# Kernel optimization log

Measured on AMD Instinct MI355X. Metric: run time of the kernel, lower is better.

Reference implementation:

```python
import math
import jax, jax.numpy as jnp
from jax import lax

D_MODEL = 1024
BATCH = 4
SEQ = 4096
DEPTH = 2

D_MIX = D_MODEL
RET_WIDTH = D_MIX // 4
SSM_WIDTH = D_MIX // 4
ATT_WIDTH = D_MIX // 2
RET_DK = 64
RET_DV = 64
RET_HEADS = RET_WIDTH // RET_DV
RET_CHUNK = 128
SSM_CPG = 16
SSM_GROUPS = SSM_WIDTH // SSM_CPG
SSM_STATE = 64
ATT_HEAD_DIM = 64
ATT_HEADS = ATT_WIDTH // ATT_HEAD_DIM
ATT_KV_HEADS = 2
ATT_GQ = ATT_HEADS // ATT_KV_HEADS
KV_WIDTH = ATT_KV_HEADS * ATT_HEAD_DIM
ATT_WINDOW = 128
ATT_BLOCK = 128
D_IN = 4 * RET_WIDTH + SSM_WIDTH + ATT_WIDTH + 2 * KV_WIDTH
N_EXPERTS = 16
EXPERT_FF = 2 * D_MODEL
EC_FACTOR = 2
DEEPNORM_ALPHA = (2.0 * DEPTH) ** 0.25
DEEPNORM_BETA = (8.0 * DEPTH) ** -0.25
LN_EPS = 1e-5
NEG_INF = -1e30


def _split_points():
    sizes = (RET_WIDTH, RET_WIDTH, RET_WIDTH, RET_WIDTH, SSM_WIDTH, ATT_WIDTH, KV_WIDTH, KV_WIDTH)
    points, acc = [], 0
    for s in sizes[:-1]:
        acc += s
        points.append(acc)
    return points


def layer_norm(x, g, b):
    xf = x.astype(jnp.float32)
    mu = jnp.mean(xf, axis=-1, keepdims=True)
    var = jnp.mean(jnp.square(xf - mu), axis=-1, keepdims=True)
    y = (xf - mu) * lax.rsqrt(var + LN_EPS) * g.astype(jnp.float32) + b.astype(jnp.float32)
    return y.astype(x.dtype)


def retention(q, k, v, g, theta):
    f32 = jnp.float32
    bsz, seq, _ = q.shape
    nc = seq // RET_CHUNK
    log_gamma = jax.nn.log_sigmoid(theta.astype(f32))
    lg_f, lg_b = log_gamma[0], log_gamma[1]
    shp = (bsz, nc, RET_CHUNK, RET_HEADS, RET_DK)
    qc = q.astype(f32).reshape(shp)
    kc = k.astype(f32).reshape(shp) * RET_DK ** -0.5
    vc = v.astype(f32).reshape(bsz, nc, RET_CHUNK, RET_HEADS, RET_DV)
    pos = jnp.arange(RET_CHUNK, dtype=f32)
    dist = pos[:, None] - pos[None, :]
    adist = jnp.abs(dist)
    dmat = jnp.where(dist >= 0, jnp.exp(lg_f[:, None, None] * adist),
                     jnp.exp(lg_b[:, None, None] * adist))
    scores = jnp.einsum('bcihd,bcjhd->bchij', qc, kc) * dmat
    inner = jnp.einsum('bchij,bcjhe->bcihe', scores, vc)
    w_f = jnp.exp(lg_f[None, :] * (RET_CHUNK - 1 - pos)[:, None])
    w_b = jnp.exp(lg_b[None, :] * pos[:, None])
    kv_f = jnp.einsum('bcjhd,bcjhe->cbhde', kc * w_f[:, :, None], vc)
    kv_b = jnp.einsum('bcjhd,bcjhe->cbhde', kc * w_b[:, :, None], vc)
    dec_f = jnp.exp(lg_f * RET_CHUNK)[None, :, None, None]
    dec_b = jnp.exp(lg_b * RET_CHUNK)[None, :, None, None]
    zero = jnp.zeros((bsz, RET_HEADS, RET_DK, RET_DV), f32)
    _, state_f = lax.scan(lambda s, kv: (dec_f * s + kv, s), zero, kv_f)
    _, state_b = lax.scan(lambda s, kv: (dec_b * s + kv, s), zero, kv_b, reverse=True)
    q_f = qc * jnp.exp(lg_f[None, :] * (pos + 1.0)[:, None])[:, :, None]
    q_b = qc * jnp.exp(lg_b[None, :] * (RET_CHUNK - pos)[:, None])[:, :, None]
    out = (inner + jnp.einsum('bcihd,cbhde->bcihe', q_f, state_f)
           + jnp.einsum('bcihd,cbhde->bcihe', q_b, state_b))
    mu = jnp.mean(out, axis=-1, keepdims=True)
    var = jnp.mean(jnp.square(out - mu), axis=-1, keepdims=True)
    out = ((out - mu) * lax.rsqrt(var + LN_EPS)).reshape(bsz, seq, RET_WIDTH)
    return (jax.nn.silu(g.astype(f32)) * out).astype(q.dtype)


def _ssm_combine(e1, e2):
    a1, b1 = e1
    a2, b2 = e2
    return a2 * a1, a2 * b1 + b2


def s5_mixer(u, lam_re, lam_im, log_step, b_re, b_im, c_re, c_im, d, w_glu, b_glu):
    f32 = jnp.float32
    bsz, seq, _ = u.shape
    lam = lax.complex(lam_re.astype(f32), lam_im.astype(f32))
    step = jnp.exp(log_step.astype(f32))[..., None]
    lam_bar = jnp.exp(lam * step)
    b = lax.complex(b_re.astype(f32), b_im.astype(f32))
    b_bar = ((lam_bar - 1.0) / lam)[..., None] * b[None]
    uf = u.astype(f32)
    ug = uf.reshape(bsz, seq, SSM_GROUPS, SSM_CPG).astype(jnp.complex64)
    bu = jnp.einsum('blgc,rgpc->rblgp', ug, b_bar)
    bu = jnp.stack([bu[0], bu[1][:, ::-1]])
    a = jnp.broadcast_to(lam_bar[:, None, None], bu.shape)
    _, states = lax.associative_scan(_ssm_combine, (a, bu), axis=2)
    states = jnp.stack([states[0], states[1][:, ::-1]])
    c = lax.complex(c_re.astype(f32), c_im.astype(f32))
    y = jnp.einsum('rgcp,rblgp->blgc', c, states).real.reshape(bsz, seq, SSM_WIDTH)
    y = jax.nn.gelu(y + d.astype(f32) * uf)
    gate = jax.nn.sigmoid(y @ w_glu.astype(f32) + b_glu.astype(f32))
    return (y * gate).astype(u.dtype)


def window_sink_attention(q, k, v, sink):
    f32 = jnp.float32
    bsz, seq, _ = q.shape
    nc = seq // ATT_BLOCK
    qb = q.reshape(bsz, nc, ATT_BLOCK, ATT_KV_HEADS, ATT_GQ, ATT_HEAD_DIM) * ATT_HEAD_DIM ** -0.5
    pad = ((0, 0), (1, 1), (0, 0), (0, 0), (0, 0))
    kp = jnp.pad(k.reshape(bsz, nc, ATT_BLOCK, ATT_KV_HEADS, ATT_HEAD_DIM), pad)
    vp = jnp.pad(v.reshape(bsz, nc, ATT_BLOCK, ATT_KV_HEADS, ATT_HEAD_DIM), pad)
    kb = jnp.concatenate([kp[:, :-2], kp[:, 1:-1], kp[:, 2:]], axis=2)
    vb = jnp.concatenate([vp[:, :-2], vp[:, 1:-1], vp[:, 2:]], axis=2)
    scores = jnp.einsum('bcqkgd,bcskd->bckgqs', qb, kb).astype(f32)
    span = jnp.arange(3 * ATT_BLOCK)
    rel = span[None, :] - ATT_BLOCK - jnp.arange(ATT_BLOCK)[:, None]
    spos = jnp.arange(nc)[:, None] * ATT_BLOCK - ATT_BLOCK + span[None, :]
    valid = (jnp.abs(rel) <= ATT_WINDOW)[None] & ((spos >= 0) & (spos < seq))[:, None, :]
    slopes = jnp.exp2(-8.0 * jnp.arange(1, ATT_HEADS + 1, dtype=f32) / ATT_HEADS)
    slopes = slopes.reshape(ATT_KV_HEADS, ATT_GQ)[None, None, :, :, None, None]
    scores = scores - slopes * jnp.abs(rel).astype(f32)
    scores = jnp.where(valid[None, :, None, None], scores, NEG_INF)
    sink_f = sink.astype(f32).reshape(ATT_KV_HEADS, ATT_GQ)[None, None, :, :, None, None]
    m = jnp.maximum(jnp.max(scores, axis=-1, keepdims=True), sink_f)
    p = jnp.exp(scores - m)
    denom = jnp.sum(p, axis=-1, keepdims=True) + jnp.exp(sink_f - m)
    probs = (p / denom).astype(v.dtype)
    out = jnp.einsum('bckgqs,bcskd->bcqkgd', probs, vb)
    return out.reshape(bsz, seq, ATT_WIDTH)


def expert_choice_ffn(x, router_w, w_gate, w_up, w_down):
    bsz, seq, _ = x.shape
    cap = EC_FACTOR * seq // N_EXPERTS
    logits = jnp.einsum('bld,de->ble', x, router_w).astype(jnp.float32)
    aff = jax.nn.softmax(logits, axis=-1)
    gates, idx = lax.top_k(jnp.swapaxes(aff, 1, 2), cap)
    bidx = jnp.arange(bsz)[:, None, None]
    xs = x[bidx, idx]
    hdn = jax.nn.silu(jnp.einsum('becd,edf->becf', xs, w_gate)) * jnp.einsum('becd,edf->becf', xs, w_up)
    out = jnp.einsum('becf,efd->becd', hdn, w_down) * gates[..., None]
    return jnp.zeros_like(x).at[bidx, idx].add(out.astype(x.dtype))


def setup_inputs(seed: int = 0) -> dict:
    key = jax.random.key(seed)
    ks = jax.random.split(key, 26)
    f32 = jnp.float32

    def nrm(k, shape, scale):
        return scale * jax.random.normal(k, shape, f32)

    x = nrm(ks[0], (BATCH, SEQ, D_MODEL), 1.0)
    ln_in_g = 1.0 + nrm(ks[1], (D_MODEL,), 0.02)
    ln_in_b = nrm(ks[2], (D_MODEL,), 0.02)
    col_scale = jnp.concatenate([
        jnp.ones((2 * RET_WIDTH,), f32), jnp.full((RET_WIDTH,), DEEPNORM_BETA, f32),
        jnp.ones((RET_WIDTH + SSM_WIDTH + ATT_WIDTH + KV_WIDTH,), f32),
        jnp.full((KV_WIDTH,), DEEPNORM_BETA, f32)])
    w_in = nrm(ks[3], (DEPTH, D_MODEL, D_IN), D_MODEL ** -0.5) * col_scale
    p_decay = 1.0 - jnp.exp2(-5.0 - jnp.arange(RET_HEADS, dtype=f32))
    ret_theta = jnp.log(p_decay / (1.0 - p_decay))[None, None, :] + nrm(ks[4], (DEPTH, 2, RET_HEADS), 0.05)
    ssm_lambda_re = -0.5 + nrm(ks[5], (DEPTH, 2, SSM_GROUPS, SSM_STATE), 0.01)
    ssm_lambda_im = jnp.pi * jnp.arange(SSM_STATE, dtype=f32) + nrm(ks[6], (DEPTH, 2, SSM_GROUPS, SSM_STATE), 0.01)
    ssm_log_step = jax.random.uniform(ks[7], (DEPTH, 2, SSM_GROUPS), f32, math.log(1e-3), math.log(1e-1))
    ssm_b_re = nrm(ks[8], (DEPTH, SSM_GROUPS, SSM_STATE, SSM_CPG), (2.0 * SSM_CPG) ** -0.5)
    ssm_b_im = nrm(ks[9], (DEPTH, SSM_GROUPS, SSM_STATE, SSM_CPG), (2.0 * SSM_CPG) ** -0.5)
    ssm_c_re = nrm(ks[10], (DEPTH, 2, SSM_GROUPS, SSM_CPG, SSM_STATE), (4.0 * SSM_STATE) ** -0.5)
    ssm_c_im = nrm(ks[11], (DEPTH, 2, SSM_GROUPS, SSM_CPG, SSM_STATE), (4.0 * SSM_STATE) ** -0.5)
    ssm_d = nrm(ks[12], (DEPTH, SSM_WIDTH), 1.0)
    ssm_w_glu = nrm(ks[13], (DEPTH, SSM_WIDTH, SSM_WIDTH), SSM_WIDTH ** -0.5)
    ssm_b_glu = nrm(ks[14], (DEPTH, SSM_WIDTH), 0.02)
    attn_sink = nrm(ks[15], (DEPTH, ATT_HEADS), 1.0)
    w_out = nrm(ks[16], (DEPTH, D_MIX, D_MODEL), D_MIX ** -0.5 * DEEPNORM_BETA)
    ln1_g = 1.0 + nrm(ks[17], (DEPTH, D_MODEL), 0.02)
    ln1_b = nrm(ks[18], (DEPTH, D_MODEL), 0.02)
    router_w = nrm(ks[19], (DEPTH, D_MODEL, N_EXPERTS), D_MODEL ** -0.5)
    exp_w_gate = nrm(ks[20], (DEPTH, N_EXPERTS, D_MODEL, EXPERT_FF), D_MODEL ** -0.5)
    exp_w_up = nrm(ks[21], (DEPTH, N_EXPERTS, D_MODEL, EXPERT_FF), D_MODEL ** -0.5 * DEEPNORM_BETA)
    exp_w_down = nrm(ks[22], (DEPTH, N_EXPERTS, EXPERT_FF, D_MODEL), EXPERT_FF ** -0.5 * DEEPNORM_BETA)
    ln2_g = 1.0 + nrm(ks[23], (DEPTH, D_MODEL), 0.02)
    ln2_b = nrm(ks[24], (DEPTH, D_MODEL), 0.02)
    return {"x": x, "ln_in_g": ln_in_g, "ln_in_b": ln_in_b, "w_in": w_in, "ret_theta": ret_theta,
            "ssm_lambda_re": ssm_lambda_re, "ssm_lambda_im": ssm_lambda_im, "ssm_log_step": ssm_log_step,
            "ssm_b_re": ssm_b_re, "ssm_b_im": ssm_b_im, "ssm_c_re": ssm_c_re, "ssm_c_im": ssm_c_im,
            "ssm_d": ssm_d, "ssm_w_glu": ssm_w_glu, "ssm_b_glu": ssm_b_glu, "attn_sink": attn_sink,
            "w_out": w_out, "ln1_g": ln1_g, "ln1_b": ln1_b, "router_w": router_w,
            "exp_w_gate": exp_w_gate, "exp_w_up": exp_w_up, "exp_w_down": exp_w_down,
            "ln2_g": ln2_g, "ln2_b": ln2_b}


def reference(x, ln_in_g, ln_in_b, w_in, ret_theta, ssm_lambda_re, ssm_lambda_im, ssm_log_step,
              ssm_b_re, ssm_b_im, ssm_c_re, ssm_c_im, ssm_d, ssm_w_glu, ssm_b_glu, attn_sink,
              w_out, ln1_g, ln1_b, router_w, exp_w_gate, exp_w_up, exp_w_down, ln2_g, ln2_b):
# ... rest of the reference not shown
```

## Files before the change

### kernel.hip

```cpp
#include <hip/hip_runtime.h>
#include <hip/hip_cooperative_groups.h>
#include <cstdio>
#include <cstdint>
namespace cg = cooperative_groups;
namespace pg8 {
#define PG8_LAS __attribute__((address_space(3)))
typedef unsigned short bf16_t;
typedef short bf16x8 __attribute__((ext_vector_type(8)));
typedef float f32x4 __attribute__((ext_vector_type(4)));
typedef unsigned u32x4 __attribute__((ext_vector_type(4)));
constexpr int BM = 256, BK = 64, HALF = 128, HTB = HALF * BK * 2  , STAGE_BYTES = 8 * HTB, NXCD = 8, WGM = 8;

__host__ __device__ __forceinline__ int lds_byte(int r, int c) { const int st = (r >> 4) * 2 + (c >> 5), rr = r & 15, cc = c & 31, ob = rr * 64 + cc * 2; return st * 1024 + (ob ^ (((ob >> 9) & 1) << 5)); }
__host__ __device__ __forceinline__ void stage_rc(int b, int& R, int& C) { const int st = b / 1024, sb = b % 1024, swz = sb ^ (((sb >> 9) & 1) << 5); R = (st >> 1) * 16 + swz / 64; C = (st & 1) * 32 + (swz % 64) / 2; }
__host__ __device__ __forceinline__ int perm32(int rho) { const int n = rho >> 4, i = rho & 15; return 8 * (i >> 2) + 4 * n + (i & 3); }

struct Unit { int pm, pn; };
struct Gemm { const bf16_t* A; const bf16_t* Bt; int M, N, K; };

struct StaticOrder {
    int nM, nN, nwg, G, c;
    __host__ __device__ void init(int M, int N, int G_, int c_) { nM = M / BM; nN = N / BM; nwg = nM * nN; G = G_; c = c_; }
    __host__ __device__ bool next(int i, Unit& u) const {
        const long L = (long)i * G + c; if (L >= nwg) return false;
// ... 438 lines not shown
        const LAS bf16_t* vbase = Vt + fr * VS + qt * 16 + fq * 4;
#pragma unroll
        for (int i = 0; i < 17; ++i) {
            const int kt = qt + i;
            const LAS bf16_t* kp = kbase + i * (16 * 72);
            f32x4 acc = {0.f, 0.f, 0.f, 0.f};
            acc = mfma16(*(const LAS bf16x8*)kp, qa0, acc); acc = mfma16(*(const LAS bf16x8*)(kp + 32), qa1, acc);
            const float pblk = ((kt < 8) ? lo_ok : ((kt >= 16) ? hi_ok : true)) ? 0.f : -1e30f;
            const float base = slope_l * (float)(16 * i - 128);
#pragma unroll
            for (int j = 0; j < 4; ++j) {
                float t = (i < 8) ? (base + sd[j]) : ((i > 8) ? -(base + sd[j]) : -fabsf(sd[j]));
                if (i == 0) t += plo[j];
                if (i == 16) t += phi[j];
                const float v = fmaf(acc[j], 0.125f, t + pblk);
                acc[j] = v; mx = fmaxf(mx, v);
            }
            s[i] = acc;
        }
        mx = fmaxf(mx, __shfl_xor(mx, 16)); mx = fmaxf(mx, __shfl_xor(mx, 32));
        float sum = 0.f;
#pragma unroll
        for (int i = 0; i < 17; ++i)
#pragma unroll
            for (int j = 0; j < 4; ++j) { const float p = __expf(s[i][j] - mx); s[i][j] = p; sum += p; }
        s[17] = (f32x4){0.f, 0.f, 0.f, 0.f};
        sum += __shfl_xor(sum, 16); sum += __shfl_xor(sum, 32);
        const float inv = 1.f / (sum + __expf(sinkv - mx));
        f32x4 o[4];
#pragma unroll
        for (int dt = 0; dt < 4; ++dt) o[dt] = (f32x4){0.f, 0.f, 0.f, 0.f};
#pragma unroll
        for (int kk = 0; kk < 9; ++kk) {
            const bf16x8 pb = pack8(s[2 * kk], s[2 * kk + 1]);
#pragma unroll
            for (int dt = 0; dt < 4; ++dt) {
                const LAS bf16_t* vp = vbase + dt * (16 * VS) + kk * 32;
                o[dt] = mfma16(cat8(*(const LAS bf16x4*)vp, *(const LAS bf16x4*)(vp + 16)), pb, o[dt]);
            }
        }
        bf16_t* op = mix + tok * DM + 512 + hq * 64 + fq * 4;
#pragma unroll
        for (int dt = 0; dt < 4; ++dt) { u32x2 wv; wv.x = pk2(o[dt][0] * inv, o[dt][1] * inv); wv.y = pk2(o[dt][2] * inv, o[dt][3] * inv); *(u32x2*)(op + dt * 16) = wv; }
    }
    __syncthreads();
}

__device__ __forceinline__ float log_sigmoid(float t) { return -log1pf(__expf(-t)); }
__device__ __forceinline__ void retkv_item(int item, const bf16_t* __restrict__ proj, float* __restrict__ kvf, float* __restrict__ kvb, const float* __restrict__ theta, LAS unsigned char* lds, int tid) {
    const int h = item & 3, c = (item >> 2) & 31, b = item >> 7;
    const float lgf = log_sigmoid(theta[h]), lgb = log_sigmoid(theta[4 + h]);
    LAS bf16_t* KTf = (LAS bf16_t*)lds; LAS bf16_t* KTb = KTf + 64 * 136; LAS bf16_t* VT = KTb + 64 * 136;
#pragma unroll
    for (int i = 0; i < 2; ++i) {
        const int id = tid + NTHR * i, j = id >> 3, ch = id & 7;
        const bf16_t* rowp = proj + (size_t)(b * SEQ + c * 128 + j) * DIN;
        const u32x4 kr = *(const u32x4*)(rowp + 256 + h * 64 + ch * 8), vr = *(const u32x4*)(rowp + 512 + h * 64 + ch * 8);
        const float wf = __expf(lgf * (float)(127 - j)) * 0.125f, wb = __expf(lgb * (float)j) * 0.125f;
        const int o = (ch * 8) * 136 + j;
        KTf[o + 0 * 136] = (bf16_t)f2bf(bflo(kr.x) * wf); KTf[o + 1 * 136] = (bf16_t)f2bf(bfhi(kr.x) * wf); KTf[o + 2 * 136] = (bf16_t)f2bf(bflo(kr.y) * wf); KTf[o + 3 * 136] = (bf16_t)f2bf(bfhi(kr.y) * wf);
        KTf[o + 4 * 136] = (bf16_t)f2bf(bflo(kr.z) * wf); KTf[o + 5 * 136] = (bf16_t)f2bf(bfhi(kr.z) * wf); KTf[o + 6 * 136] = (bf16_t)f2bf(bflo(kr.w) * wf); KTf[o + 7 * 136] = (bf16_t)f2bf(bfhi(kr.w) * wf);
        KTb[o + 0 * 136] = (bf16_t)f2bf(bflo(kr.x) * wb); KTb[o + 1 * 136] = (bf16_t)f2bf(bfhi(kr.x) * wb); KTb[o + 2 * 136] = (bf16_t)f2bf(bflo(kr.y) * wb); KTb[o + 3 * 136] = (bf16_t)f2bf(bfhi(kr.y) * wb);
        KTb[o + 4 * 136] = (bf16_t)f2bf(bflo(kr.z) * wb); KTb[o + 5 * 136] = (bf16_t)f2bf(bfhi(kr.z) * wb); KTb[o + 6 * 136] = (bf16_t)f2bf(bflo(kr.w) * wb); KTb[o + 7 * 136] = (bf16_t)f2bf(bfhi(kr.w) * wb);
        VT[o + 0 * 136] = (bf16_t)(vr.x & 0xffffu); VT[o + 1 * 136] = (bf16_t)(vr.x >> 16); VT[o + 2 * 136] = (bf16_t)(vr.y & 0xffffu); VT[o + 3 * 136] = (bf16_t)(vr.y >> 16);
        VT[o + 4 * 136] = (bf16_t)(vr.z & 0xffffu); VT[o + 5 * 136] = (bf16_t)(vr.z >> 16); VT[o + 6 * 136] = (bf16_t)(vr.w & 0xffffu); VT[o + 7 * 136] = (bf16_t)(vr.w >> 16);
    }
    __syncthreads();
    const int lane = tid & 63, w = tid >> 6, fr = lane & 15, fq = lane >> 4;
    const size_t obase = (size_t)((b * 32 + c) * 4 + h) * 4096;
#pragma unroll
    for (int i = 0; i < 4; ++i) {
        const int job = w * 4 + i, dirb = job >> 4, et = (job >> 2) & 3, dt = job & 3;
        const LAS bf16_t* ap = VT + (et * 16 + fr) * 136 + fq * 8;
        const LAS bf16_t* bp = (dirb ? KTb : KTf) + (dt * 16 + fr) * 136 + fq * 8;
        f32x4 acc = {0.f, 0.f, 0.f, 0.f};
#pragma unroll
        for (int ks = 0; ks < 4; ++ks) acc = mfma16(*(const LAS bf16x8*)(ap + ks * 32), *(const LAS bf16x8*)(bp + ks * 32), acc);
        float* op = (dirb ? kvb : kvf) + obase + (et * 16 + fq * 4) * 64 + dt * 16 + fr;
        op[0] = acc[0]; op[64] = acc[1]; op[128] = acc[2]; op[192] = acc[3];
    }
    __syncthreads();
}
__device__ __forceinline__ void retout_item(int item, const bf16_t* __restrict__ proj, const float* __restrict__ stf, const float* __restrict__ stb, bf16_t* __restrict__ mix, const float* __restrict__ theta, LAS unsigned char* lds, int tid) {
    const int h = item & 3, c = (item >> 2) & 31, b = item >> 7;
    const float lgf = log_sigmoid(theta[h]), lgb = log_sigmoid(theta[4 + h]);
    LAS bf16_t* Qs = (LAS bf16_t*)lds; LAS bf16_t* Ks = Qs + 128 * 72; LAS bf16_t* VT = Ks + 128 * 72; LAS bf16_t* SFt = VT + 64 * 136; LAS bf16_t* SBt = SFt + 64 * 72;
#pragma unroll
    for (int i = 0; i < 2; ++i) {
        const int id = tid + NTHR * i, j = id >> 3, ch = id & 7;
        const bf16_t* rowp = proj + (size_t)(b * SEQ + c * 128 + j) * DIN;
        const u32x4 qr = *(const u32x4*)(rowp + h * 64 + ch * 8), kr = *(const u32x4*)(rowp + 256 + h * 64 + ch * 8), vr = *(const u32x4*)(rowp + 512 + h * 64 + ch * 8);
        *(LAS u32x4*)(Qs + j * 72 + ch * 8) = qr; *(LAS u32x4*)(Ks + j * 72 + ch * 8) = kr;
        const int o = (ch * 8) * 136 + j;
        VT[o + 0 * 136] = (bf16_t)(vr.x & 0xffffu); VT[o + 1 * 136] = (bf16_t)(vr.x >> 16); VT[o + 2 * 136] = (bf16_t)(vr.y & 0xffffu); VT[o + 3 * 136] = (bf16_t)(vr.y >> 16);
        VT[o + 4 * 136] = (bf16_t)(vr.z & 0xffffu); VT[o + 5 * 136] = (bf16_t)(vr.z >> 16); VT[o + 6 * 136] = (bf16_t)(vr.w & 0xffffu); VT[o + 7 * 136] = (bf16_t)(vr.w >> 16);
    }
    const size_t sbase = (size_t)((b * 32 + c) * 4 + h) * 4096;
#pragma unroll
    for (int i = 0; i < 8; ++i) { const int id = tid + NTHR * i, e = id >> 6, d = id & 63; SFt[e * 72 + d] = (bf16_t)f2bf(stf[sbase + id]); SBt[e * 72 + d] = (bf16_t)f2bf(stb[sbase + id]); }
    __syncthreads();
    const int lane = tid & 63, it = tid >> 6, fr = lane & 15, fq = lane >> 4;
    const int ipos = it * 16 + fr;
    const LAS bf16_t* qp = Qs + ipos * 72 + fq * 8;
    const bf16x8 qb0 = *(const LAS bf16x8*)qp, qb1 = *(const LAS bf16x8*)(qp + 32);
    f32x4 st[8];
#pragma unroll
    for (int jt = 0; jt < 8; ++jt) {
        const LAS bf16_t* kp = Ks + (jt * 16 + fr) * 72 + fq * 8;
        f32x4 acc = {0.f, 0.f, 0.f, 0.f};
        acc = mfma16(*(const LAS bf16x8*)kp, qb0, acc); acc = mfma16(*(const LAS bf16x8*)(kp + 32), qb1, acc);
#pragma unroll
        for (int jj = 0; jj < 4; ++jj) { const int dij = ipos - (jt * 16 + fq * 4 + jj); const float dec = dij >= 0 ? __expf(lgf * (float)dij) : __expf(lgb * (float)(-dij)); acc[jj] *= 0.125f * dec; }
        st[jt] = acc;
    }
    f32x4 o[4], ff[4], fb[4];
#pragma unroll
    for (int et = 0; et < 4; ++et) { o[et] = (f32x4){0.f, 0.f, 0.f, 0.f}; ff[et] = o[et]; fb[et] = o[et]; }
#pragma unroll
    for (int kk = 0; kk < 4; ++kk) {
        const bf16x8 pb = pack8(st[2 * kk], st[2 * kk + 1]);
#pragma unroll
        for (int et = 0; et < 4; ++et) { const LAS bf16_t* vp = VT + (et * 16 + fr) * 136 + kk * 32 + fq * 4; o[et] = mfma16(cat8(*(const LAS bf16x4*)vp, *(const LAS bf16x4*)(vp + 16)), pb, o[et]); }
    }
#pragma unroll
    for (int et = 0; et < 4; ++et) {
        const LAS bf16_t* fp = SFt + (et * 16 + fr) * 72 + fq * 8; const LAS bf16_t* bp = SBt + (et * 16 + fr) * 72 + fq * 8;
        ff[et] = mfma16(*(const LAS bf16x8*)fp, qb0, ff[et]); ff[et] = mfma16(*(const LAS bf16x8*)(fp + 32), qb1, ff[et]);
        fb[et] = mfma16(*(const LAS bf16x8*)bp, qb0, fb[et]); fb[et] = mfma16(*(const LAS bf16x8*)(bp + 32), qb1, fb[et]);
    }
    const float cf = __expf(lgf * (float)(ipos + 1)), cb = __expf(lgb * (float)(128 - ipos));
    float s = 0.f;
#pragma unroll
    for (int et = 0; et < 4; ++et) { o[et] = o[et] + ff[et] * cf + fb[et] * cb; s += (o[et][0] + o[et][1]) + (o[et][2] + o[et][3]); }
    s += __shfl_xor(s, 16); s += __shfl_xor(s, 32);
    const float mean = s * (1.f / 64.f); float s2 = 0.f;
#pragma unroll
    for (int et = 0; et < 4; ++et) { o[et] = o[et] - mean; s2 += (o[et][0] * o[et][0] + o[et][1] * o[et][1]) + (o[et][2] * o[et][2] + o[et][3] * o[et][3]); }
    s2 += __shfl_xor(s2, 16); s2 += __shfl_xor(s2, 32);
    const float rstd = 1.f / sqrtf(s2 * (1.f / 64.f) + LN_EPS);
    const size_t tok = (size_t)b * SEQ + c * 128 + ipos;
    const bf16_t* gp = proj + tok * DIN + 768 + h * 64 + fq * 4;
    bf16_t* op = mix + tok * DM + h * 64 + fq * 4;
#pragma unroll
    for (int et = 0; et < 4; ++et) {
        const u32x2 gr = *(const u32x2*)(gp + et * 16);
        const float g0 = bflo(gr.x), g1 = bfhi(gr.x), g2 = bflo(gr.y), g3 = bfhi(gr.y);
        const float y0 = o[et][0] * rstd * (g0 / (1.f + __expf(-g0))), y1 = o[et][1] * rstd * (g1 / (1.f + __expf(-g1)));
        const float y2 = o[et][2] * rstd * (g2 / (1.f + __expf(-g2))), y3 = o[et][3] * rstd * (g3 / (1.f + __expf(-g3)));
        u32x2 wv; wv.x = pk2(y0, y1); wv.y = pk2(y2, y3); *(u32x2*)(op + et * 16) = wv;
    }
    __syncthreads();
}

__device__ __forceinline__ void s5_load_u(const bf16_t* __restrict__ proj, int b, int ch, LAS bf16_t* U, int tid) {
#pragma unroll
    for (int i = 0; i < 2; ++i) { const int id = tid + NTHR * i, s = id >> 5, c8 = id & 31;
        *(LAS u32x4*)(U + s * 256 + c8 * 8) = *(const u32x4*)(proj + (size_t)(b * SEQ + ch * S5T + s) * DIN + 1024 + c8 * 8); }
}
__device__ __forceinline__ void s5_bu_tiles(const LAS bf16_t* U, const bf16_t* __restrict__ BT  , LAS bf16_t* X, int XS, int qd, int w, int fr, int fq) {
    const int wg = w >> 1, mt = w & 1, g = qd * 4 + wg;
    bf16x8 uf = {0, 0, 0, 0, 0, 0, 0, 0};
    if (fq < 2) uf = *(const LAS bf16x8*)(U + (mt * 16 + fr) * 256 + g * 16 + fq * 8);
    const bf16_t* btp = BT + (size_t)(g * 256 + fr) * 32 + fq * 8;
    LAS bf16_t* xp = X + (mt * 16 + fr) * XS + wg * 256 + fq * 4;
    bf16x8 bf[16];
#pragma unroll
    for (int nt = 0; nt < 16; ++nt) bf[nt] = *(const bf16x8*)(btp + nt * 16 * 32);
#pragma unroll
    for (int nt = 0; nt < 16; ++nt) {
        f32x4 acc = {0.f, 0.f, 0.f, 0.f};
        acc = mfma16(bf[nt], uf, acc);
        u32x2 wv; wv.x = pk2(acc[0], acc[1]); wv.y = pk2(acc[2], acc[3]);
        *(LAS u32x2*)(xp + nt * 16) = wv;
    }
}

template <bool WRITE>
__device__ __forceinline__ void s5_recur(LAS bf16_t* xq, int XS, int r, float lr_, float li_, float& xr, float& xi) {
    unsigned bw[32];
#pragma unroll
    for (int k = 0; k < 32; ++k) bw[k] = *(const LAS unsigned*)(xq + k * XS);
    if (r == 0) {
#pragma unroll
        for (int s = 0; s < 32; ++s) {
            const float nr = fmaf(lr_, xr, fmaf(-li_, xi, bflo(bw[s]))), ni = fmaf(lr_, xi, fmaf(li_, xr, bfhi(bw[s])));
            xr = nr; xi = ni;
            if (WRITE) *(LAS unsigned*)(xq + s * XS) = pk2(xr, xi);
        }
    } else {
#pragma unroll
        for (int s = 31; s >= 0; --s) {
            const float nr = fmaf(lr_, xr, fmaf(-li_, xi, bflo(bw[s]))), ni = fmaf(lr_, xi, fmaf(li_, xr, bfhi(bw[s])));
            xr = nr; xi = ni;
            if (WRITE) *(LAS unsigned*)(xq + s * XS) = pk2(xr, xi);
        }
    }
}
__device__ __forceinline__ void s5e_item(int item, const bf16_t* __restrict__ proj, const float* __restrict__ tab  , const bf16_t* __restrict__ BT,
                                         float* __restrict__ E, LAS unsigned char* lds, int tid) {
    const int ch = item & (S5NCH - 1), b = item / S5NCH;
    constexpr int XS = 1032;
    LAS bf16_t* U = (LAS bf16_t*)lds;
    LAS bf16_t* X = (LAS bf16_t*)(lds + 16384);
    s5_load_u(proj, b, ch, U, tid);
    __syncthreads();
    const int gl = tid >> 7, r = (tid >> 6) & 1, p = tid & 63;
    const int lane = tid & 63, w = tid >> 6, fr = lane & 15, fq = lane >> 4;
#pragma unroll 1
    for (int qd = 0; qd < 4; ++qd) {
        const int g = qd * 4 + gl;
        const f32x4 t0 = *(const f32x4*)(tab + (size_t)((r * 16 + g) * 64 + p) * 8);
        s5_bu_tiles(U, BT, X, XS, qd, w, fr, fq);
        __syncthreads();
        float xr = 0.f, xi = 0.f;
        s5_recur<false>(X + gl * 256 + r * 128 + p * 2, XS, r, t0[0], t0[1], xr, xi);
        float2 ev; ev.x = xr; ev.y = xi;
        ((float2*)E)[(size_t)(((b * S5NCH + ch) * 16 + g) * 2 + r) * 64 + p] = ev;
        __syncthreads();
    }
}
__device__ __forceinline__ void s5out_item(int item, const bf16_t* __restrict__ proj, const float* __restrict__ tab, const bf16_t* __restrict__ BT,
                                           const bf16_t* __restrict__ CT  , const float* __restrict__ dvec, const bf16_t* __restrict__ wgluT, const float* __restrict__ bglu,
                                           const float* __restrict__ CIN, bf16_t* __restrict__ mix, LAS unsigned char* lds, int tid) {
    const int ch = item & (S5NCH - 1), b = item / S5NCH;
    constexpr int XS = 1032, YS = 264;
    LAS bf16_t* U = (LAS bf16_t*)lds;
    LAS bf16_t* X = (LAS bf16_t*)(lds + 16384);
    LAS bf16_t* Y = (LAS bf16_t*)(lds + 16384 + 66048);
    s5_load_u(proj, b, ch, U, tid);
    const int gl = tid >> 7, r = (tid >> 6) & 1, p = tid & 63;
    const int lane = tid & 63, w = tid >> 6, fr = lane & 15, fq = lane >> 4;
    const int wg = w >> 1, mt = w & 1;
    __syncthreads();
#pragma unroll 1
    for (int qd = 0; qd < 4; ++qd) {
        const int g = qd * 4 + gl, gq = qd * 4 + wg;
        const f32x4 t0 = *(const f32x4*)(tab + (size_t)((r * 16 + g) * 64 + p) * 8);
        const float2 cin = ((const float2*)CIN)[(size_t)(((b * S5NCH + ch) * 16 + g) * 2 + r) * 64 + p];
        bf16x8 cf[8];
#pragma unroll
        for (int ks = 0; ks < 8; ++ks) cf[ks] = *(const bf16x8*)(CT + (size_t)(gq * 16 + fr) * 256 + ks * 32 + fq * 8);
        s5_bu_tiles(U, BT, X, XS, qd, w, fr, fq);
        __syncthreads();
        float xr = cin.x, xi = cin.y;
        s5_recur<true>(X + gl * 256 + r * 128 + p * 2, XS, r, t0[0], t0[1], xr, xi);
        __syncthreads();
        {
            const LAS bf16_t* xp = X + (mt * 16 + fr) * XS + wg * 256 + fq * 8;
            f32x4 acc = {0.f, 0.f, 0.f, 0.f};
#pragma unroll
            for (int ks = 0; ks < 8; ++ks) acc = mfma16(cf[ks], *(const LAS bf16x8*)(xp + ks * 32), acc);
            const int s = mt * 16 + fr, chn = gq * 16 + fq * 4;
            const f32x4 dv = *(const f32x4*)(dvec + chn);
            const u32x2 uw = *(const LAS u32x2*)(U + s * 256 + chn);
            const float uu[4] = {bflo(uw.x), bfhi(uw.x), bflo(uw.y), bfhi(uw.y)};
            float gl4[4];
#pragma unroll
            for (int jj = 0; jj < 4; ++jj) {
                const float yv = acc[jj] + dv[jj] * uu[jj];
                const float t = 0.7978845608028654f * (yv + 0.044715f * yv * yv * yv);
                gl4[jj] = yv * (1.f - 1.f / (1.f + __expf(2.f * t)));
            }
            u32x2 yw; yw.x = pk2(gl4[0], gl4[1]); yw.y = pk2(gl4[2], gl4[3]);
            *(LAS u32x2*)(Y + s * YS + chn) = yw;
        }
        __syncthreads();
    }
    {
        bf16x8 yf[8];
#pragma unroll
        for (int ks = 0; ks < 8; ++ks) yf[ks] = *(const LAS bf16x8*)(Y + (mt * 16 + fr) * YS + ks * 32 + fq * 8);
        const int s = mt * 16 + fr;
        bf16_t* orow = mix + (size_t)(b * SEQ + ch * S5T + s) * DM + 256;
#pragma unroll
        for (int i = 0; i < 4; ++i) {
            const int nt = (w >> 1) * 4 + i;
            const bf16_t* ap = wgluT + (size_t)(nt * 16 + fr) * 256 + fq * 8;
            f32x4 acc = {0.f, 0.f, 0.f, 0.f};
#pragma unroll
            for (int ks = 0; ks < 8; ++ks) acc = mfma16(*(const bf16x8*)(ap + ks * 32), yf[ks], acc);
            const int n0 = nt * 16 + fq * 4;
            const f32x4 bg = *(const f32x4*)(bglu + n0);
            const u32x2 yw = *(const LAS u32x2*)(Y + s * YS + n0);
            const float yv[4] = {bflo(yw.x), bfhi(yw.x), bflo(yw.y), bfhi(yw.y)};
            float ov[4];
#pragma unroll
            for (int jj = 0; jj < 4; ++jj) ov[jj] = yv[jj] / (1.f + __expf(-(acc[jj] + bg[jj])));
            u32x2 ow; ow.x = pk2(ov[0], ov[1]); ow.y = pk2(ov[2], ov[3]);
            *(u32x2*)(orow + n0) = ow;
        }
    }
    __syncthreads();
}

__device__ __forceinline__ void phase_scan(const Args& a, int l, int tid) {
    unsigned char* ws = a.ws;
    const int lane = tid & 63, wave = tid >> 6;
    {
        const float* tab = (const float*)(ws + WS_S5TAB) + (size_t)l * 2048 * 8;
        const float2* __restrict__ E = (const float2*)(ws + WS_S5E); float2* __restrict__ C = (float2*)(ws + WS_S5C);
        for (int wv = blockIdx.x; wv < 128; wv += gridDim.x) if (wave == 0) {
            const int p = lane, r = wv & 1, g = (wv >> 1) & 15, b = wv >> 5;
            const float* tp = tab + (size_t)((r * 16 + g) * 64 + p) * 8;
            const float tr = tp[4], ti = tp[5];
            float xr = 0.f, xi = 0.f;
            for (int k0 = 0; k0 < S5NCH; k0 += 32) {
                float2 e[32];
#pragma unroll
                for (int k = 0; k < 32; ++k) { const int ch = r ? (S5NCH - 1 - (k0 + k)) : (k0 + k); e[k] = E[(size_t)(((b * S5NCH + ch) * 16 + g) * 2 + r) * 64 + p]; }
#pragma unroll
                for (int k = 0; k < 32; ++k) { const int ch = r ? (S5NCH - 1 - (k0 + k)) : (k0 + k);
                    float2 cv; cv.x = xr; cv.y = xi; C[(size_t)(((b * S5NCH + ch) * 16 + g) * 2 + r) * 64 + p] = cv;
                    const float nr = fmaf(tr, xr, fmaf(-ti, xi, e[k].x)), ni = fmaf(tr, xi, fmaf(ti, xr, e[k].y));
                    xr = nr; xi = ni; }
            }
        }
    }
    {
        const float* theta = a.in[4] + l * 8;
        const float* __restrict__ kvf = (const float*)(ws + WS_KVF); const float* __restrict__ kvb = (const float*)(ws + WS_KVB);
        float* __restrict__ stf = (float*)(ws + WS_STF); float* __restrict__ stb = (float*)(ws + WS_STB);
        for (int gid = blockIdx.x * NTHR + tid; gid < 131072; gid += gridDim.x * NTHR) {
            const int el = gid & 4095, dir = (gid >> 12) & 1, h = (gid >> 13) & 3, b = gid >> 15;
            const float dec = __expf(log_sigmoid(theta[dir * 4 + h]) * 128.f);
            const float* __restrict__ kv = dir ? kvb : kvf; float* __restrict__ st = dir ? stb : stf;
            float s = 0.f;
            for (int c0 = 0; c0 < 32; c0 += 16) {
                float kk[16];
#pragma unroll
                for (int k = 0; k < 16; ++k) { const int c = dir ? (31 - (c0 + k)) : (c0 + k); kk[k] = kv[(size_t)((b * 32 + c) * 4 + h) * 4096 + el]; }
#pragma unroll
                for (int k = 0; k < 16; ++k) { const int c = dir ? (31 - (c0 + k)) : (c0 + k); st[(size_t)((b * 32 + c) * 4 + h) * 4096 + el] = s; s = fmaf(dec, s, kk[k]); }
            }
        }
    }
}

__device__ __forceinline__ void phase_ln1_router(const Args& a, int l, LAS unsigned char* lds, int tid) {
    unsigned char* ws = a.ws;
    const int lane = tid & 63, wave = tid >> 6;
    LAS float* rwT = (LAS float*)lds;
    const float* rw = a.in[19] + (size_t)l * DM * NE;
    for (int i = tid; i < DM * NE; i += NTHR) rwT[(i & 15) * DM + (i >> 4)] = rw[i];
    __syncthreads();
    const float* pre = (const float*)(ws + WS_RA);
    float* afft = (float*)(ws + WS_AFFT);
    const int gw = blockIdx.x * NWAVES + wave, NGW = gridDim.x * NWAVES;
    const bool b5 = (lane & 32) != 0, b4 = (lane & 16) != 0, b3 = (lane & 8) != 0, b2 = (lane & 4) != 0;
    f32x4 vn[4];
    if (gw < MTOK) {
#pragma unroll
        for (int j = 0; j < 4; ++j) vn[j] = ((const f32x4*)(pre + (size_t)gw * DM))[lane + 64 * j];
    }
    for (int m = gw; m < MTOK; m += NGW) {
        f32x4 v[4];
#pragma unroll
        for (int j = 0; j < 4; ++j) v[j] = vn[j];
        if (m + NGW < MTOK) {
#pragma unroll
            for (int j = 0; j < 4; ++j) vn[j] = ((const f32x4*)(pre + (size_t)(m + NGW) * DM))[lane + 64 * j];
        }
        ln_rows4(v, a.in[17] + l * DM, a.in[18] + l * DM, lane);
        store_row(v, nullptr, (bf16_t*)(ws + WS_HBF) + (size_t)m * DM, lane);
        float sp[16];
#pragma unroll
        for (int eg = 0; eg < 4; ++eg) {
#pragma unroll
            for (int ee = 0; ee < 4; ++ee) { const int e = eg * 4 + ee; float s = 0.f;
#pragma unroll
                for (int j = 0; j < 4; ++j) { const f32x4 wv = *(const LAS f32x4*)(rwT + e * DM + 256 * j + 4 * lane); s += (v[j][0] * wv[0] + v[j][1] * wv[1]) + (v[j][2] * wv[2] + v[j][3] * wv[3]); }
                sp[e] = s; }
            asm volatile("" ::: "memory");
        }
        float t8[8], t4[4], t2[2];
#pragma unroll
        for (int i = 0; i < 8; ++i) { const float snd = b5 ? sp[i] : sp[i + 8], kp = b5 ? sp[i + 8] : sp[i]; t8[i] = kp + __shfl_xor(snd, 32); }
#pragma unroll
        for (int i = 0; i < 4; ++i) { const float snd = b4 ? t8[i] : t8[i + 4], kp = b4 ? t8[i + 4] : t8[i]; t4[i] = kp + __shfl_xor(snd, 16); }
#pragma unroll
        for (int i = 0; i < 2; ++i) { const float snd = b3 ? t4[i] : t4[i + 2], kp = b3 ? t4[i + 2] : t4[i]; t2[i] = kp + __shfl_xor(snd, 8); }
        float lgt; { const float snd = b2 ? t2[0] : t2[1], kp = b2 ? t2[1] : t2[0]; lgt = kp + __shfl_xor(snd, 4); }
        lgt += __shfl_xor(lgt, 1); lgt += __shfl_xor(lgt, 2);
        float mx = lgt;
#pragma unroll
        for (int o = 4; o < 64; o <<= 1) mx = fmaxf(mx, __shfl_xor(mx, o));
        const float ex = expf(lgt - mx);
        float sum = ex;
#pragma unroll
        for (int o = 4; o < 64; o <<= 1) sum += __shfl_xor(sum, o);
        const int b = m / SEQ, t = m % SEQ;
        if ((lane & 3) == 0) afft[(size_t)(b * NE + (lane >> 2)) * SEQ + t] = ex / sum;
    }
    __syncthreads();
}

__device__ __forceinline__ void select_item(int item, const Args& a, LAS unsigned char* lds, int tid) {
    unsigned char* ws = a.ws;
    const int q = item & 3, e = (item >> 2) & 15, b = item >> 6;
    const int lane = tid & 63, wave = tid >> 6;
    LAS unsigned* red = (LAS unsigned*)lds;
    LAS int* sel = (LAS int*)(lds + 1024);
    const float* av = (const float*)(ws + WS_AFFT) + (size_t)(b * NE + e) * SEQ + tid * 8;
    const f32x4 va = *(const f32x4*)av, vb = *(const f32x4*)(av + 4);
    unsigned v[8] = {__float_as_uint(va[0]), __float_as_uint(va[1]), __float_as_uint(va[2]), __float_as_uint(va[3]), __float_as_uint(vb[0]), __float_as_uint(vb[1]), __float_as_uint(vb[2]), __float_as_uint(vb[3])};
    unsigned x = 0u;
    for (int bit = 30; bit >= 0; --bit) {
        const unsigned cand = x | (1u << bit);
        unsigned cnt = 0u;
#pragma unroll
        for (int j = 0; j < 8; ++j) cnt += (unsigned)__popcll(__ballot(v[j] >= cand));
        LAS unsigned* rb = red + (bit & 1) * 8;
        if (lane == 0) rb[wave] = cnt;
        __syncthreads();
        unsigned tot = 0u;
#pragma unroll
        for (int k = 0; k < 8; ++k) tot += rb[k];
        if (tot >= (unsigned)CAP) x = cand;
    }
    unsigned mycnt = 0u;
#pragma unroll
    for (int j = 0; j < 8; ++j) mycnt += (v[j] > x ? 1u : 0u) + (v[j] == x ? 0x10000u : 0u);
    unsigned inc = mycnt;
#pragma unroll
    for (int o = 1; o < 64; o <<= 1) { const unsigned t = __shfl_up(inc, o); if (lane >= o) inc += t; }
    LAS unsigned* wsum = red + 64;
    __syncthreads();
    if (lane == 63) wsum[wave] = inc;
    __syncthreads();
    unsigned wpre = 0u, total = 0u;
#pragma unroll
    for (int k = 0; k < 8; ++k) { const unsigned t = wsum[k]; if (k < wave) wpre += t; total += t; }
    const unsigned excl = wpre + inc - mycnt;
    unsigned gtb = excl & 0xffffu, eqb = excl >> 16;
    const unsigned need = (unsigned)CAP - (total & 0xffffu);
    const int rowbase = (e * NB + b) * CAP;
    int* idx = (int*)(ws + WS_IDX); float* gate = (float*)(ws + WS_GATE); int* slotmap = (int*)(ws + WS_SLOT);
    const bool own_tok = ((tid >> 7) == q);
#pragma unroll
    for (int j = 0; j < 8; ++j) {
        const bool isgt = v[j] > x, iseq = v[j] == x;
// ... 274 lines not shown
```

Baseline: 1.816 ms.

## Restructure S5 chunk kernels to wave-private LDS with prefetched per-pass fragments

The S5 state-expansion and output items are reorganised so each wave owns one channel group and works in a private LDS tile. It runs four passes (group, direction) with B/C fragments and decay table values prefetched one pass ahead. This removes the block-wide U staging buffer and most __syncthreads barriers, replacing them with per-wave lgkmcnt waits, and the C-projection accumulates across both directions in registers. Divides in the GELU and GLU epilogues become hardware reciprocals, which trades a little precision, and the GLU loop unroll is reduced, all aimed at lower barrier and LDS overhead at the cost of more register pressure.

```diff
diff --git a/kernel.hip b/kernel.hip
--- a/kernel.hip
+++ b/kernel.hip
@@ -614,127 +614,151 @@
     __syncthreads();
 }
 
-__device__ __forceinline__ void s5_load_u(const bf16_t* __restrict__ proj, int b, int ch, LAS bf16_t* U, int tid) {
-#pragma unroll
-    for (int i = 0; i < 2; ++i) { const int id = tid + NTHR * i, s = id >> 5, c8 = id & 31;
-        *(LAS u32x4*)(U + s * 256 + c8 * 8) = *(const u32x4*)(proj + (size_t)(b * SEQ + ch * S5T + s) * DIN + 1024 + c8 * 8); }
-}
-__device__ __forceinline__ void s5_bu_tiles(const LAS bf16_t* U, const bf16_t* __restrict__ BT  , LAS bf16_t* X, int XS, int qd, int w, int fr, int fq) {
-    const int wg = w >> 1, mt = w & 1, g = qd * 4 + wg;
-    bf16x8 uf = {0, 0, 0, 0, 0, 0, 0, 0};
-    if (fq < 2) uf = *(const LAS bf16x8*)(U + (mt * 16 + fr) * 256 + g * 16 + fq * 8);
-    const bf16_t* btp = BT + (size_t)(g * 256 + fr) * 32 + fq * 8;
-    LAS bf16_t* xp = X + (mt * 16 + fr) * XS + wg * 256 + fq * 4;
-    bf16x8 bf[16];
-#pragma unroll
-    for (int nt = 0; nt < 16; ++nt) bf[nt] = *(const bf16x8*)(btp + nt * 16 * 32);
-#pragma unroll
-    for (int nt = 0; nt < 16; ++nt) {
-        f32x4 acc = {0.f, 0.f, 0.f, 0.f};
-        acc = mfma16(bf[nt], uf, acc);
-        u32x2 wv; wv.x = pk2(acc[0], acc[1]); wv.y = pk2(acc[2], acc[3]);
-        *(LAS u32x2*)(xp + nt * 16) = wv;
-    }
-}
-
+constexpr int S5XS = 136;
+struct S5Pass { bf16x8 bf[8]; f32x4 t0; };
+__device__ __forceinline__ void s5_fetch(S5Pass& P, const float* __restrict__ tab, const bf16_t* __restrict__ BT, int g, int r, int lane) {
+    const int fr = lane & 15, fq = lane >> 4;
+    P.t0 = *(const f32x4*)(tab + (size_t)((r * 16 + g) * 64 + lane) * 8);
+    const bf16_t* btp = BT + (size_t)(g * 256 + r * 128 + fr) * 32 + fq * 8;
+#pragma unroll
+    for (int nt = 0; nt < 8; ++nt) P.bf[nt] = *(const bf16x8*)(btp + nt * 16 * 32);
+}
+__device__ __forceinline__ void s5_bu(LAS bf16_t* Xw, const S5Pass& P, bf16x8 uf0, bf16x8 uf1, int lane) {
+    const int fr = lane & 15, fq = lane >> 4;
+#pragma unroll
+    for (int mt = 0; mt < 2; ++mt)
+#pragma unroll
+        for (int nt = 0; nt < 8; ++nt) {
+            f32x4 acc = {0.f, 0.f, 0.f, 0.f};
+            acc = mfma16(P.bf[nt], mt ? uf1 : uf0, acc);
+            u32x2 wv; wv.x = pk2(acc[0], acc[1]); wv.y = pk2(acc[2], acc[3]);
+            *(LAS u32x2*)(Xw + (mt * 16 + fr) * S5XS + nt * 16 + fq * 4) = wv;
+        }
+    asm volatile("s_waitcnt lgkmcnt(0)" ::: "memory");
+}
 template <bool WRITE>
-__device__ __forceinline__ void s5_recur(LAS bf16_t* xq, int XS, int r, float lr_, float li_, float& xr, float& xi) {
-    unsigned bw[32];
-#pragma unroll
-    for (int k = 0; k < 32; ++k) bw[k] = *(const LAS unsigned*)(xq + k * XS);
-    if (r == 0) {
-#pragma unroll
-        for (int s = 0; s < 32; ++s) {
-            const float nr = fmaf(lr_, xr, fmaf(-li_, xi, bflo(bw[s]))), ni = fmaf(lr_, xi, fmaf(li_, xr, bfhi(bw[s])));
-            xr = nr; xi = ni;
-            if (WRITE) *(LAS unsigned*)(xq + s * XS) = pk2(xr, xi);
-        }
-    } else {
-#pragma unroll
-        for (int s = 31; s >= 0; --s) {
-            const float nr = fmaf(lr_, xr, fmaf(-li_, xi, bflo(bw[s]))), ni = fmaf(lr_, xi, fmaf(li_, xr, bfhi(bw[s])));
-            xr = nr; xi = ni;
-            if (WRITE) *(LAS unsigned*)(xq + s * XS) = pk2(xr, xi);
-        }
-    }
-}
+__device__ __forceinline__ void s5_recur(LAS bf16_t* xq, int r, float lr_, float li_, float& xr, float& xi) {
+#pragma unroll 1
+    for (int blk = 0; blk < 4; ++blk) {
+        LAS bf16_t* q = xq + (r ? (3 - blk) : blk) * (8 * S5XS);
+        unsigned bw[8];
+#pragma unroll
+        for (int k = 0; k < 8; ++k) bw[k] = *(const LAS unsigned*)(q + k * S5XS);
+        if (r == 0) {
+#pragma unroll
+            for (int s = 0; s < 8; ++s) {
+                const float nr = fmaf(lr_, xr, fmaf(-li_, xi, bflo(bw[s]))), ni = fmaf(lr_, xi, fmaf(li_, xr, bfhi(bw[s])));
+                xr = nr; xi = ni;
+                if (WRITE) *(LAS unsigned*)(q + s * S5XS) = pk2(xr, xi);
+            }
+        } else {
+#pragma unroll
+            for (int s = 7; s >= 0; --s) {
+                const float nr = fmaf(lr_, xr, fmaf(-li_, xi, bflo(bw[s]))), ni = fmaf(lr_, xi, fmaf(li_, xr, bfhi(bw[s])));
+                xr = nr; xi = ni;
+                if (WRITE) *(LAS unsigned*)(q + s * S5XS) = pk2(xr, xi);
+            }
+        }
+    }
+    if (WRITE) asm volatile("s_waitcnt lgkmcnt(0)" ::: "memory");
+}
+__device__ __forceinline__ void s5_ufrag(const bf16_t* __restrict__ proj, int b, int ch, int g, int lane, bf16x8& uf0, bf16x8& uf1) {
+    const int fr = lane & 15, fq = lane >> 4;
+    uf0 = (bf16x8){0, 0, 0, 0, 0, 0, 0, 0}; uf1 = uf0;
+    if (fq < 2) { const bf16_t* up = proj + (size_t)(b * SEQ + ch * S5T + fr) * DIN + 1024 + g * 16 + fq * 8; uf0 = *(const bf16x8*)up; uf1 = *(const bf16x8*)(up + (size_t)16 * DIN); }
+}
+
 __device__ __forceinline__ void s5e_item(int item, const bf16_t* __restrict__ proj, const float* __restrict__ tab  , const bf16_t* __restrict__ BT,
                                          float* __restrict__ E, LAS unsigned char* lds, int tid) {
     const int ch = item & (S5NCH - 1), b = item / S5NCH;
-    constexpr int XS = 1032;
-    LAS bf16_t* U = (LAS bf16_t*)lds;
-    LAS bf16_t* X = (LAS bf16_t*)(lds + 16384);
-    s5_load_u(proj, b, ch, U, tid);
-    __syncthreads();
-    const int gl = tid >> 7, r = (tid >> 6) & 1, p = tid & 63;
-    const int lane = tid & 63, w = tid >> 6, fr = lane & 15, fq = lane >> 4;
+    const int lane = tid & 63, w = tid >> 6;
+    LAS bf16_t* Xw = (LAS bf16_t*)lds + w * (32 * S5XS);
+    S5Pass cur;
+    s5_fetch(cur, tab, BT, w, 0, lane);
+    bf16x8 uf0, uf1;
+    s5_ufrag(proj, b, ch, w, lane, uf0, uf1);
 #pragma unroll 1
-    for (int qd = 0; qd < 4; ++qd) {
-        const int g = qd * 4 + gl;
-        const f32x4 t0 = *(const f32x4*)(tab + (size_t)((r * 16 + g) * 64 + p) * 8);
-        s5_bu_tiles(U, BT, X, XS, qd, w, fr, fq);
-        __syncthreads();
+    for (int ps = 0; ps < 4; ++ps) {
+        const int g = w + 8 * (ps >> 1), r = ps & 1;
+        const float lr_ = cur.t0[0], li_ = cur.t0[1];
+        s5_bu(Xw, cur, uf0, uf1, lane);
+        if (ps < 3) s5_fetch(cur, tab, BT, w + 8 * ((ps + 1) >> 1), (ps + 1) & 1, lane);
+        if (ps == 1) s5_ufrag(proj, b, ch, w + 8, lane, uf0, uf1);
         float xr = 0.f, xi = 0.f;
-        s5_recur<false>(X + gl * 256 + r * 128 + p * 2, XS, r, t0[0], t0[1], xr, xi);
+        s5_recur<false>(Xw + lane * 2, r, lr_, li_, xr, xi);
         float2 ev; ev.x = xr; ev.y = xi;
-        ((float2*)E)[(size_t)(((b * S5NCH + ch) * 16 + g) * 2 + r) * 64 + p] = ev;
-        __syncthreads();
-    }
+        ((float2*)E)[(size_t)(((b * S5NCH + ch) * 16 + g) * 2 + r) * 64 + lane] = ev;
+        asm volatile("s_waitcnt lgkmcnt(0)" ::: "memory");
+    }
+    __syncthreads();
 }
 __device__ __forceinline__ void s5out_item(int item, const bf16_t* __restrict__ proj, const float* __restrict__ tab, const bf16_t* __restrict__ BT,
                                            const bf16_t* __restrict__ CT  , const float* __restrict__ dvec, const bf16_t* __restrict__ wgluT, const float* __restrict__ bglu,
                                            const float* __restrict__ CIN, bf16_t* __restrict__ mix, LAS unsigned char* lds, int tid) {
     const int ch = item & (S5NCH - 1), b = item / S5NCH;
-    constexpr int XS = 1032, YS = 264;
-    LAS bf16_t* U = (LAS bf16_t*)lds;
-    LAS bf16_t* X = (LAS bf16_t*)(lds + 16384);
-    LAS bf16_t* Y = (LAS bf16_t*)(lds + 16384 + 66048);
-    s5_load_u(proj, b, ch, U, tid);
-    const int gl = tid >> 7, r = (tid >> 6) & 1, p = tid & 63;
+    constexpr int YS = 264;
     const int lane = tid & 63, w = tid >> 6, fr = lane & 15, fq = lane >> 4;
-    const int wg = w >> 1, mt = w & 1;
-    __syncthreads();
+    LAS bf16_t* Xw = (LAS bf16_t*)lds + w * (32 * S5XS);
+    LAS bf16_t* Y = (LAS bf16_t*)(lds + 8 * 32 * S5XS * 2);
+    S5Pass cur; bf16x8 ccf[4]; float2 ccin;
+    s5_fetch(cur, tab, BT, w, 0, lane);
+    ccin = ((const float2*)CIN)[(size_t)(((b * S5NCH + ch) * 16 + w) * 2 + 0) * 64 + lane];
+#pragma unroll
+    for (int ks = 0; ks < 4; ++ks) ccf[ks] = *(const bf16x8*)(CT + (size_t)(w * 16 + fr) * 256 + ks * 32 + fq * 8);
+    bf16x8 uf0, uf1;
+    s5_ufrag(proj, b, ch, w, lane, uf0, uf1);
+    f32x4 ya0 = {0.f, 0.f, 0.f, 0.f}, ya1 = ya0;
 #pragma unroll 1
-    for (int qd = 0; qd < 4; ++qd) {
-        const int g = qd * 4 + gl, gq = qd * 4 + wg;
-        const f32x4 t0 = *(const f32x4*)(tab + (size_t)((r * 16 + g) * 64 + p) * 8);
-        const float2 cin = ((const float2*)CIN)[(size_t)(((b * S5NCH + ch) * 16 + g) * 2 + r) * 64 + p];
-        bf16x8 cf[8];
-#pragma unroll
-        for (int ks = 0; ks < 8; ++ks) cf[ks] = *(const bf16x8*)(CT + (size_t)(gq * 16 + fr) * 256 + ks * 32 + fq * 8);
-        s5_bu_tiles(U, BT, X, XS, qd, w, fr, fq);
-        __syncthreads();
-        float xr = cin.x, xi = cin.y;
-        s5_recur<true>(X + gl * 256 + r * 128 + p * 2, XS, r, t0[0], t0[1], xr, xi);
-        __syncthreads();
-        {
-            const LAS bf16_t* xp = X + (mt * 16 + fr) * XS + wg * 256 + fq * 8;
-            f32x4 acc = {0.f, 0.f, 0.f, 0.f};
-#pragma unroll
-            for (int ks = 0; ks < 8; ++ks) acc = mfma16(cf[ks], *(const LAS bf16x8*)(xp + ks * 32), acc);
-            const int s = mt * 16 + fr, chn = gq * 16 + fq * 4;
+    for (int ps = 0; ps < 4; ++ps) {
+        const int g = w + 8 * (ps >> 1), r = ps & 1;
+        const int gn = w + 8 * ((ps + 1) >> 1), rn = (ps + 1) & 1;
+        const float lr_ = cur.t0[0], li_ = cur.t0[1];
+        s5_bu(Xw, cur, uf0, uf1, lane);
+        if (ps < 3) s5_fetch(cur, tab, BT, gn, rn, lane);
+        if (ps == 1) s5_ufrag(proj, b, ch, w + 8, lane, uf0, uf1);
+        float xr = ccin.x, xi = ccin.y;
+        s5_recur<true>(Xw + lane * 2, r, lr_, li_, xr, xi);
+        if (ps < 3) ccin = ((const float2*)CIN)[(size_t)(((b * S5NCH + ch) * 16 + gn) * 2 + rn) * 64 + lane];
+#pragma unroll
+        for (int ks = 0; ks < 4; ++ks) {
+            ya0 = mfma16(ccf[ks], *(const LAS bf16x8*)(Xw + fr * S5XS + ks * 32 + fq * 8), ya0);
+            ya1 = mfma16(ccf[ks], *(const LAS bf16x8*)(Xw + (16 + fr) * S5XS + ks * 32 + fq * 8), ya1);
+        }
+        if (ps < 3) {
+#pragma unroll
+            for (int ks = 0; ks < 4; ++ks) ccf[ks] = *(const bf16x8*)(CT + (size_t)(gn * 16 + fr) * 256 + rn * 128 + ks * 32 + fq * 8);
+        }
+        if (r == 1) {
+            const int chn = g * 16 + fq * 4;
             const f32x4 dv = *(const f32x4*)(dvec + chn);
-            const u32x2 uw = *(const LAS u32x2*)(U + s * 256 + chn);
-            const float uu[4] = {bflo(uw.x), bfhi(uw.x), bflo(uw.y), bfhi(uw.y)};
-            float gl4[4];
-#pragma unroll
-            for (int jj = 0; jj < 4; ++jj) {
-                const float yv = acc[jj] + dv[jj] * uu[jj];
-                const float t = 0.7978845608028654f * (yv + 0.044715f * yv * yv * yv);
-                gl4[jj] = yv * (1.f - 1.f / (1.f + __expf(2.f * t)));
+#pragma unroll
+            for (int mt = 0; mt < 2; ++mt) {
+                const int s = mt * 16 + fr;
+                const u32x2 uw = *(const u32x2*)(proj + (size_t)(b * SEQ + ch * S5T + s) * DIN + 1024 + chn);
+                const float uu[4] = {bflo(uw.x), bfhi(uw.x), bflo(uw.y), bfhi(uw.y)};
+                float gl4[4];
+#pragma unroll
+                for (int jj = 0; jj < 4; ++jj) {
+                    const float yv = (mt ? ya1[jj] : ya0[jj]) + dv[jj] * uu[jj];
+                    const float t = 0.7978845608028654f * (yv + 0.044715f * yv * yv * yv);
+                    gl4[jj] = yv * (1.f - __builtin_amdgcn_rcpf(1.f + __expf(2.f * t)));
+                }
+                u32x2 yw; yw.x = pk2(gl4[0], gl4[1]); yw.y = pk2(gl4[2], gl4[3]);
+                *(LAS u32x2*)(Y + s * YS + chn) = yw;
             }
-            u32x2 yw; yw.x = pk2(gl4[0], gl4[1]); yw.y = pk2(gl4[2], gl4[3]);
-            *(LAS u32x2*)(Y + s * YS + chn) = yw;
-        }
-        __syncthreads();
-    }
+            ya0 = (f32x4){0.f, 0.f, 0.f, 0.f}; ya1 = ya0;
+        }
+        asm volatile("s_waitcnt lgkmcnt(0)" ::: "memory");
+    }
+    __syncthreads();
     {
+        const int mt = w & 1;
         bf16x8 yf[8];
 #pragma unroll
         for (int ks = 0; ks < 8; ++ks) yf[ks] = *(const LAS bf16x8*)(Y + (mt * 16 + fr) * YS + ks * 32 + fq * 8);
         const int s = mt * 16 + fr;
         bf16_t* orow = mix + (size_t)(b * SEQ + ch * S5T + s) * DM + 256;
-#pragma unroll
+#pragma unroll 2
         for (int i = 0; i < 4; ++i) {
             const int nt = (w >> 1) * 4 + i;
             const bf16_t* ap = wgluT + (size_t)(nt * 16 + fr) * 256 + fq * 8;
@@ -747,7 +771,7 @@
             const float yv[4] = {bflo(yw.x), bfhi(yw.x), bflo(yw.y), bfhi(yw.y)};
             float ov[4];
 #pragma unroll
-            for (int jj = 0; jj < 4; ++jj) ov[jj] = yv[jj] / (1.f + __expf(-(acc[jj] + bg[jj])));
+            for (int jj = 0; jj < 4; ++jj) ov[jj] = yv[jj] * __builtin_amdgcn_rcpf(1.f + __expf(-(acc[jj] + bg[jj])));
             u32x2 ow; ow.x = pk2(ov[0], ov[1]); ow.y = pk2(ov[2], ov[3]);
             *(u32x2*)(orow + n0) = ow;
         }
```

Measured after the change: 1.730 ms. 1.05x faster.
